# Performance work log

Measured on AMD Instinct MI355X. Metric: run time of the kernel, lower is better.

Reference implementation:

```python
import jax, jax.numpy as jnp
from jax import lax

D_MODEL = 1024
BATCH = 4
SEQ = 4096
DEPTH = 2
DEC_BATCH = 128
DEC_SEQ = 1
PAST_LEN = 8192

N_MIXERS = 2
HEAD_DIM = 64
RWKV_HEADS = D_MODEL // HEAD_DIM
DECAY_LORA = 64
AAA_LORA = 64
GATE_LORA = 128
N_MIX_VEC = 6
ATT_HEADS = D_MODEL // HEAD_DIM
KV_HEADS = 4
GROUP = ATT_HEADS // KV_HEADS
WINDOW = 128
ATT_BLOCK = 128
ROPE_DIM = HEAD_DIM // 4
ROPE_THETA = 500000.0
D_FF = 4 * D_MODEL
N_RWKV = (DEPTH + N_MIXERS - 1) // N_MIXERS
N_ATTN = DEPTH // N_MIXERS
NORM_EPS = 1e-6
LNX_EPS = 64e-5
N_ADA = 6


def rms_norm(x, g):
    xf = x.astype(jnp.float32)
    y = xf * lax.rsqrt(jnp.mean(xf * xf, axis=-1, keepdims=True) + NORM_EPS)
    return (y * g.astype(jnp.float32)).astype(x.dtype)


def ada_params(c, w, b):
    m = jax.nn.silu(c) @ w + b
    m = m.reshape(c.shape[0], N_ADA, 1, D_MODEL)
    return [m[:, i] for i in range(N_ADA)]


def pre_norm(x, g, shift, scale):
    return rms_norm(x, g) * (1 + scale) + shift


def rope_partial(x, pos):
    half = ROPE_DIM // 2
    inv_freq = ROPE_THETA ** (-jnp.arange(half, dtype=jnp.float32) / half)
    ang = pos.astype(jnp.float32)[:, None] * inv_freq[None, :]
    cos = jnp.cos(ang)[:, None, :]
    sin = jnp.sin(ang)[:, None, :]
    xf = x[..., :ROPE_DIM].astype(jnp.float32)
    x1, x2 = xf[..., :half], xf[..., half:]
    rot = jnp.concatenate([x1 * cos - x2 * sin, x2 * cos + x1 * sin], axis=-1).astype(x.dtype)
    return jnp.concatenate([rot, x[..., ROPE_DIM:]], axis=-1)


def sink_softmax(scores, sink):
    s = sink[:, :, None, None]
    m = jnp.maximum(jnp.max(scores, axis=-1, keepdims=True), s)
    p = jnp.exp(scores - m)
    return p / (jnp.sum(p, axis=-1, keepdims=True) + jnp.exp(s - m))


def sq_relu_mlp(h, w_up, w_down):
    return jnp.square(jax.nn.relu(h @ w_up)) @ w_down


def wkv7_step(state, inp):
    r_t, w_t, k_t, v_t, a_t, b_t = inp
    sa = jnp.einsum('bhij,bhj->bhi', state, a_t)
    state = (state * w_t[:, :, None, :] + sa[..., None] * b_t[:, :, None, :]
             + v_t[..., None] * k_t[:, :, None, :])
    y = jnp.einsum('bhij,bhj->bhi', state, r_t)
    return state, y


def rwkv7_time_mix(h, shift_prev, wkv_prev, mix, w_r, w_k, w_v, w_o, w0, w1, w2,
                   a0, a1, a2, g1, g2, k_k, k_a, r_k, lnx_g, lnx_b):
    B, S, D = h.shape
    H, N = RWKV_HEADS, HEAD_DIM
    f32 = jnp.float32
    prev = jnp.concatenate([shift_prev[:, None, :].astype(h.dtype), h[:, :-1]], axis=1)
    xx = prev - h
    xr, xw, xk, xv, xa, xg = [h + xx * mix[i] for i in range(N_MIX_VEC)]
    r = xr @ w_r
    k = xk @ w_k
    v = xv @ w_v
    w = -jax.nn.softplus(-(w0 + jnp.tanh(xw @ w1) @ w2)) - 0.5
    a = jax.nn.sigmoid(a0 + (xa @ a1) @ a2)
    g = jax.nn.sigmoid(xg @ g1) @ g2
    heads = lambda t: t.reshape(B, S, H, N).astype(f32)
    kk = heads(k * k_k)
    kk = kk / jnp.maximum(jnp.sqrt(jnp.sum(kk * kk, axis=-1, keepdims=True)), 1e-12)
    k = k * (1 + (a - 1) * k_a)
    r_h, k_h, v_h, a_h = heads(r), heads(k), heads(v), heads(a)
    decay = jnp.exp(-jnp.exp(heads(w)))
    seq_first = lambda t: jnp.moveaxis(t, 1, 0)
    xs = tuple(seq_first(t) for t in (r_h, decay, k_h, v_h, -kk, kk * a_h))
    state, y = lax.scan(wkv7_step, wkv_prev.astype(f32), xs)
    y = jnp.moveaxis(y, 0, 1)
    mu = jnp.mean(y, axis=-1, keepdims=True)
    var = jnp.mean(jnp.square(y - mu), axis=-1, keepdims=True)
    y = ((y - mu) * lax.rsqrt(var + LNX_EPS) * lnx_g.astype(f32).reshape(H, N)
         + lnx_b.astype(f32).reshape(H, N))
    bonus = jnp.sum(r_h * k_h * r_k.astype(f32), axis=-1, keepdims=True) * v_h
    out = ((y + bonus).reshape(B, S, D).astype(h.dtype) * g) @ w_o
    return out, h[:, -1], state.astype(wkv_prev.dtype)


def qkv_proj(h, w_qkv, b_qkv, pos):
    B, S, _ = h.shape
    qkv = h @ w_qkv + b_qkv
    nq, nk = ATT_HEADS * HEAD_DIM, KV_HEADS * HEAD_DIM
    q = qkv[..., :nq].reshape(B, S, ATT_HEADS, HEAD_DIM)
    k = qkv[..., nq:nq + nk].reshape(B, S, KV_HEADS, HEAD_DIM)
    v = qkv[..., nq + nk:].reshape(B, S, KV_HEADS, HEAD_DIM)
    return rope_partial(q, pos), rope_partial(k, pos), v


def swa_prompt(h, w_qkv, b_qkv, w_o, sink):
    B, S, _ = h.shape
    pos = jnp.arange(S, dtype=jnp.int32)
    q, k, v = qkv_proj(h, w_qkv, b_qkv, pos)
    nb = S // ATT_BLOCK
    qb = q.reshape(B, nb, ATT_BLOCK, KV_HEADS, GROUP, HEAD_DIM)
    kb = k.reshape(B, nb, ATT_BLOCK, KV_HEADS, HEAD_DIM)
    vb = v.reshape(B, nb, ATT_BLOCK, KV_HEADS, HEAD_DIM)

    def with_prev(t):
        prev = jnp.concatenate([jnp.zeros_like(t[:, :1]), t[:, :-1]], axis=1)
        return jnp.concatenate([prev, t], axis=2)

    kw, vw = with_prev(kb), with_prev(vb)
    scores = jnp.einsum('bnqkgd,bnskd->bnkgqs', qb, kw,
                        preferred_element_type=jnp.float32) * (HEAD_DIM ** -0.5)
    blk = jnp.arange(nb, dtype=jnp.int32)[:, None, None]
    qpos = blk * ATT_BLOCK + jnp.arange(ATT_BLOCK, dtype=jnp.int32)[None, :, None]
    kpos = (blk - 1) * ATT_BLOCK + jnp.arange(2 * ATT_BLOCK, dtype=jnp.int32)[None, None, :]
    mask = (kpos <= qpos) & (kpos >= qpos - WINDOW) & (kpos >= 0)
    scores = jnp.where(mask[None, :, None, None], scores, -jnp.inf)
    probs = sink_softmax(scores, sink.astype(jnp.float32).reshape(KV_HEADS, GROUP)).astype(h.dtype)
    o = jnp.einsum('bnkgqs,bnskd->bnqkgd', probs, vw).reshape(B, S, ATT_HEADS * HEAD_DIM)
    w_keep = min(WINDOW, S)
    return o @ w_o, k[:, S - w_keep:], v[:, S - w_keep:]


def swa_sample(h, k_buf, v_buf, w_qkv, b_qkv, w_o, sink):
    B, S, _ = h.shape
    W = k_buf.shape[1]
    qpos = PAST_LEN + jnp.arange(S, dtype=jnp.int32)
    q, k, v = qkv_proj(h, w_qkv, b_qkv, qpos)
    k_all = jnp.concatenate([k_buf.astype(k.dtype), k], axis=1)
    v_all = jnp.concatenate([v_buf.astype(v.dtype), v], axis=1)
    kpos = jnp.concatenate([PAST_LEN - W + jnp.arange(W, dtype=jnp.int32), qpos])
    mask = (kpos[None, :] <= qpos[:, None]) & (kpos[None, :] >= qpos[:, None] - WINDOW)
    qg = q.reshape(B, S, KV_HEADS, GROUP, HEAD_DIM)
    scores = jnp.einsum('bqkgd,bskd->bkgqs', qg, k_all,
                        preferred_element_type=jnp.float32) * (HEAD_DIM ** -0.5)
    scores = jnp.where(mask, scores, -jnp.inf)
    probs = sink_softmax(scores, sink.astype(jnp.float32).reshape(KV_HEADS, GROUP)).astype(h.dtype)
    o = jnp.einsum('bkgqs,bskd->bqkgd', probs, v_all).reshape(B, S, ATT_HEADS * HEAD_DIM)
    return o @ w_o, k_all[:, S:], v_all[:, S:]


def setup_inputs(seed: int = 0) -> dict:
    key = jax.random.key(seed)
    ks = iter(jax.random.split(key, 64))
    f32 = jnp.float32

    def nrm(shape, scale):
        return jax.random.normal(next(ks), shape, f32) * scale

    def uni(shape, lo, hi):
        return jax.random.uniform(next(ks), shape, f32, lo, hi)

    D, H, N = D_MODEL, RWKV_HEADS, HEAD_DIM
    w_buf = min(WINDOW, PAST_LEN)
    qkv_out = (ATT_HEADS + 2 * KV_HEADS) * HEAD_DIM
    return {
        'x_prompt': nrm((BATCH, SEQ, D), 1.0),
        'x_sample': nrm((DEC_BATCH, DEC_SEQ, D), 1.0),
        'c_prompt': nrm((BATCH, D), 1.0),
        'c_sample': nrm((DEC_BATCH, D), 1.0),
        'state_wkv': nrm((N_RWKV, DEC_BATCH, H, N, N), 0.3),
        'state_shift': nrm((N_RWKV, DEC_BATCH, D), 1.0),
        'cache_k': nrm((N_ATTN, DEC_BATCH, w_buf, KV_HEADS, HEAD_DIM), 1.0),
        'cache_v': nrm((N_ATTN, DEC_BATCH, w_buf, KV_HEADS, HEAD_DIM), 1.0),
        'norm1_g': 1.0 + nrm((DEPTH, D), 0.05),
        'norm2_g': 1.0 + nrm((DEPTH, D), 0.05),
        'ada_w': nrm((DEPTH, D, N_ADA * D), 0.5 * D ** -0.5),
        'ada_b': nrm((DEPTH, N_ADA * D), 0.02),
        'mlp_up': nrm((DEPTH, D, D_FF), D ** -0.5),
        'mlp_down': nrm((DEPTH, D_FF, D), D_FF ** -0.5),
        'final_g': 1.0 + nrm((D,), 0.05),
        'rw_mix': uni((N_RWKV, N_MIX_VEC, D), 0.0, 1.0),
        'rw_wr': nrm((N_RWKV, D, D), D ** -0.5),
        'rw_wk': nrm((N_RWKV, D, D), D ** -0.5),
        'rw_wv': nrm((N_RWKV, D, D), D ** -0.5),
        'rw_wo': nrm((N_RWKV, D, D), D ** -0.5),
        'rw_w0': uni((N_RWKV, D), -6.0, 1.0),
        'rw_w1': nrm((N_RWKV, D, DECAY_LORA), D ** -0.5),
        'rw_w2': nrm((N_RWKV, DECAY_LORA, D), 0.5 * DECAY_LORA ** -0.5),
        'rw_a0': nrm((N_RWKV, D), 0.5),
        'rw_a1': nrm((N_RWKV, D, AAA_LORA), D ** -0.5),
        'rw_a2': nrm((N_RWKV, AAA_LORA, D), 0.5 * AAA_LORA ** -0.5),
        'rw_g1': nrm((N_RWKV, D, GATE_LORA), D ** -0.5),
        'rw_g2': nrm((N_RWKV, GATE_LORA, D), GATE_LORA ** -0.5),
        'rw_kk': 0.85 + nrm((N_RWKV, D), 0.05),
        'rw_ka': 1.0 + nrm((N_RWKV, D), 0.05),
        'rw_rk': nrm((N_RWKV, H, N), 0.1),
        'rw_lnx_g': 1.0 + nrm((N_RWKV, D), 0.05),
        'rw_lnx_b': nrm((N_RWKV, D), 0.02),
        'at_wqkv': nrm((N_ATTN, D, qkv_out), D ** -0.5),
        'at_bqkv': nrm((N_ATTN, qkv_out), 0.02),
        'at_wo': nrm((N_ATTN, ATT_HEADS * HEAD_DIM, D), (ATT_HEADS * HEAD_DIM) ** -0.5),
        'at_sink': nrm((N_ATTN, ATT_HEADS), 1.0),
    }


def reference(x_prompt, x_sample, c_prompt, c_sample, state_wkv, state_shift, cache_k, cache_v,
              norm1_g, norm2_g, ada_w, ada_b, mlp_up, mlp_down, final_g,
              rw_mix, rw_wr, rw_wk, rw_wv, rw_wo, rw_w0, rw_w1, rw_w2, rw_a0, rw_a1, rw_a2,
              rw_g1, rw_g2, rw_kk, rw_ka, rw_rk, rw_lnx_g, rw_lnx_b,
              at_wqkv, at_bqkv, at_wo, at_sink):
    xp, xs = x_prompt, x_sample
    bp = xp.shape[0]
    wkv_p, wkv_s, sh_p, sh_s = [], [], [], []
    k_p, k_s, v_p, v_s = [], [], [], []
    for i in range(DEPTH):
        mp = ada_params(c_prompt, ada_w[i], ada_b[i])
        ms = ada_params(c_sample, ada_w[i], ada_b[i])
        hp = pre_norm(xp, norm1_g[i], mp[0], mp[1])
        hs = pre_norm(xs, norm1_g[i], ms[0], ms[1])
        j = i // N_MIXERS
        if i % N_MIXERS == 0:
            prm = (rw_mix[j], rw_wr[j], rw_wk[j], rw_wv[j], rw_wo[j], rw_w0[j], rw_w1[j], rw_w2[j],
                   rw_a0[j], rw_a1[j], rw_a2[j], rw_g1[j], rw_g2[j], rw_kk[j], rw_ka[j], rw_rk[j],
                   rw_lnx_g[j], rw_lnx_b[j])
            zero_shift = jnp.zeros((bp, D_MODEL), hp.dtype)
            zero_wkv = jnp.zeros((bp, RWKV_HEADS, HEAD_DIM, HEAD_DIM), hp.dtype)
            op, shift_new_p, wkv_new_p = rwkv7_time_mix(hp, zero_shift, zero_wkv, *prm)
            os_, shift_new_s, wkv_new_s = rwkv7_time_mix(hs, state_shift[j], state_wkv[j], *prm)
            sh_p.append(shift_new_p)
# ... rest of the reference not shown
```

## Files before the change

### kernel.hip

```cpp
#include <hip/hip_runtime.h>
#include <hip/hip_cooperative_groups.h>
#include <cstdio>
namespace cg = cooperative_groups;

typedef unsigned short u16;
typedef __attribute__((ext_vector_type(8))) short bf16x8;
typedef __attribute__((ext_vector_type(4))) float f32x4;

constexpr int NP = 16384, MROWS = 16512, MPAD = 16640;
constexpr int NTHR = 512;
constexpr size_t MEG = 1048576;
constexpr int LDH = 1088, LDU = 4160;

constexpr size_t O_Y = 0, O_WKVP = 16908288, O_WKVS = 17170432, O_SHP = 25559040, O_SHS = 25563136,
                 O_KP = 25694208, O_KS = 25825280, O_VP = 30019584, O_VS = 30150656;

constexpr size_t WT_WR = 0, WT_WK = WT_WR + 1024 * LDH, WT_WV = WT_WK + 1024 * LDH, WT_WO = WT_WV + 1024 * LDH,
                 WT_W1 = WT_WO + 1024 * LDH, WT_A1 = WT_W1 + 64 * LDH, WT_G1 = WT_A1 + 64 * LDH, WT_W2 = WT_G1 + 128 * LDH,
                 WT_A2 = WT_W2 + 65536, WT_G2 = WT_A2 + 65536, WT_UP0 = WT_G2 + 131072, WT_DN0 = WT_UP0 + 4096 * LDH,
                 WT_QKV = WT_DN0 + 1024 * LDU, WT_WO1 = WT_QKV + 1536 * LDH, WT_UP1 = WT_WO1 + 1024 * LDH,
                 WT_DN1 = WT_UP1 + 4096 * LDH, WT_END = WT_DN1 + 1024 * LDU;
constexpr size_t WS_WT = 0;
constexpr size_t WS_H = WS_WT + WT_END * 2;
constexpr size_t WS_ZR = WS_H + (size_t)MPAD * LDH * 2;
// ... 229 lines not shown
      }
#pragma unroll
      for (int j = 0; j < 4; ++j) *(uint4*)(base + LDS_A_BYTES + (32 * j) * LDS_ROW) = S.rb[j];
    };
    if constexpr (!MIX) {
      gload(SB, 0);
      if (nk > 1) gload(SA, 1);
      lstore(SB, 0);
      if (nk > 2) gload(SB, 2);
      BAR_SYNC();
#pragma unroll 1
      for (int kt = 0; kt < nk; kt += 2) {
        if (kt + 1 < nk) {
          lstore(SA, 1);
          if (kt + 3 < nk) gload(SA, kt + 3);
        }
        BAR_SYNC();
        if (kt + 1 < nk) {
          if (kt + 2 < nk) {
            lstore(SB, 0);
            if (kt + 4 < nk) gload(SB, kt + 4);
          }
          BAR_SYNC();
        }
      }
    } else {
      gload(SA, 0);
      lstore(SA, 0);
      if (nk > 1) gload(SA, 1);
      BAR_SYNC();
#pragma unroll 1
      for (int kt = 0; kt < nk; ++kt) {
        if (kt + 1 < nk) {
          lstore(SA, (kt + 1) & 1);
          if (kt + 2 < nk) gload(SA, kt + 2);
        }
        BAR_SYNC();
      }
    }
  } else {
    const int wm = w >> 1, wn = w & 1, lr = lane & 15, lg = lane >> 4;
    f32x4 acc[8][4];
#pragma unroll
    for (int i = 0; i < 8; ++i)
#pragma unroll
      for (int j = 0; j < 4; ++j) acc[i][j] = f32x4{0.f, 0.f, 0.f, 0.f};
    BAR_SYNC();
#pragma unroll 1
    for (int kt = 0; kt < nk; ++kt) {
      const char* sa = lds + (kt & 1) * LDS_STAGE + (wm * 128 + lr) * LDS_ROW + lg * 16;
      const char* sb = lds + (kt & 1) * LDS_STAGE + LDS_A_BYTES + (wn * 64 + lr) * LDS_ROW + lg * 16;
      bf16x8 bq[2][4], aq[3];
#pragma unroll
      for (int ni = 0; ni < 4; ++ni) bq[0][ni] = *(const bf16x8*)(sb + ni * 16 * LDS_ROW);
      aq[0] = *(const bf16x8*)(sa);
      aq[1] = *(const bf16x8*)(sa + 16 * LDS_ROW);
#pragma unroll
      for (int ni = 0; ni < 4; ++ni) bq[1][ni] = *(const bf16x8*)(sb + ni * 16 * LDS_ROW + 64);
#pragma unroll
      for (int st = 0; st < 16; ++st) {
        if (st + 2 < 16) aq[(st + 2) % 3] = *(const bf16x8*)(sa + ((st + 2) & 7) * 16 * LDS_ROW + ((st + 2) >> 3) * 64);
#pragma unroll
        for (int ni = 0; ni < 4; ++ni)
          acc[st & 7][ni] = __builtin_amdgcn_mfma_f32_16x16x32_bf16(bq[st >> 3][ni], aq[st % 3], acc[st & 7][ni], 0, 0, 0);
        __builtin_amdgcn_sched_barrier(0);
      }
      BAR_SYNC();
    }
    epi(acc, wm, wn, lr, lg);
  }
}

constexpr int LDS_STAGE2 = 2 * LDS_A_BYTES;
template <class Epi>
__device__ __forceinline__ void gemm_tile256(const u16* __restrict__ A, int lda, const u16* __restrict__ Bt, int ldb, int K, int m0,
                                             int n0, char* lds, Epi&& epi) {
  int tid = threadIdx.x;
  asm volatile("" : "+v"(tid));
  const int lane = tid & 63, w = __builtin_amdgcn_readfirstlane(tid >> 6);
  const int wm = w >> 2, wn = w & 3, lr = lane & 15, lg = lane >> 4;
  const int kc = tid & 7, r0 = tid >> 3;
  const int nk = K >> 6;
  const u16* Ab = A + (size_t)(m0 + r0) * lda + kc * 8;
  const u16* Bb = Bt + (size_t)(n0 + r0) * ldb + kc * 8;
  struct LSet {
    uint4 ra[4], rb[4];
  };
  LSet S;
  auto gload = [&](LSet& R, int kt) {
    const int ko = kt * 64;
#pragma unroll
    for (int i = 0; i < 4; ++i) {
      R.ra[i] = *(const uint4*)(Ab + (size_t)(64 * i) * lda + ko);
      R.rb[i] = *(const uint4*)(Bb + (size_t)(64 * i) * ldb + ko);
    }
  };
  auto lstore = [&](LSet& R, int s) {
    char* base = lds + s * LDS_STAGE2 + r0 * LDS_ROW + kc * 16;
#pragma unroll
    for (int i = 0; i < 4; ++i) {
      *(uint4*)(base + (64 * i) * LDS_ROW) = R.ra[i];
      *(uint4*)(base + LDS_A_BYTES + (64 * i) * LDS_ROW) = R.rb[i];
    }
  };
  f32x4 acc[8][4];
#pragma unroll
  for (int i = 0; i < 8; ++i)
#pragma unroll
    for (int j = 0; j < 4; ++j) acc[i][j] = f32x4{0.f, 0.f, 0.f, 0.f};
  gload(S, 0);
  lstore(S, 0);
  BAR_SYNC();
#pragma unroll 1
  for (int kt = 0; kt < nk; ++kt) {
    gload(S, kt + 1 < nk ? kt + 1 : kt);
    const char* sa = lds + (kt & 1) * LDS_STAGE2 + (wm * 128 + lr) * LDS_ROW + lg * 16;
    const char* sb = lds + (kt & 1) * LDS_STAGE2 + LDS_A_BYTES + (wn * 64 + lr) * LDS_ROW + lg * 16;
    bf16x8 bq[4], aq[3];
#pragma unroll
    for (int ni = 0; ni < 4; ++ni) bq[ni] = *(const bf16x8*)(sb + ni * 16 * LDS_ROW);
    aq[0] = *(const bf16x8*)(sa);
    aq[1] = *(const bf16x8*)(sa + 16 * LDS_ROW);
#pragma unroll
    for (int st = 0; st < 16; ++st) {
      if (st + 2 < 16) aq[(st + 2) % 3] = *(const bf16x8*)(sa + ((st + 2) & 7) * 16 * LDS_ROW + ((st + 2) >> 3) * 64);
#pragma unroll
      for (int ni = 0; ni < 4; ++ni)
        acc[st & 7][ni] = __builtin_amdgcn_mfma_f32_16x16x32_bf16(bq[ni], aq[st % 3], acc[st & 7][ni], 0, 0, 0);
      if (st == 7) {
#pragma unroll
        for (int ni = 0; ni < 4; ++ni) bq[ni] = *(const bf16x8*)(sb + ni * 16 * LDS_ROW + 64);
      }
      __builtin_amdgcn_sched_barrier(0);
    }
    lstore(S, (kt + 1) & 1);
    BAR_SYNC();
  }
  epi(acc, wm, wn, lr, lg);
}

#define EPI_FOREACH(acc, ...)                                    \
  _Pragma("unroll") for (int mi = 0; mi < 8; ++mi) {             \
    const int row = m0 + wm * 128 + mi * 16 + lr;                \
    _Pragma("unroll") for (int ni = 0; ni < 4; ++ni) {           \
      const int col0 = n0 + wn * 64 + ni * 16 + lg * 4;          \
      const f32x4 v = acc[mi][ni];                               \
      __VA_ARGS__                                                \
    }                                                            \
    __builtin_amdgcn_sched_barrier(0);                           \
  }
#define EPI_ARGS f32x4(&acc)[8][4], int wm, int wn, int lr, int lg

__device__ __forceinline__ void conv_job(const float* __restrict__ src, u16* __restrict__ dst, int K, int N, int ldk, float* tl, int rot) {
  const int tid = threadIdx.x;
  const int tn = N >> 6, nt = (K >> 6) * tn;
  const int G = gridDim.x;
  int start = ((int)blockIdx.x + G - (rot % G)) % G;
  for (int t = start; t < nt; t += G) {
    const int k0 = (t / tn) << 6, n0 = (t % tn) << 6;
#pragma unroll
    for (int i = 0; i < 8; ++i) {
      int e = tid + 512 * i;
      tl[(e >> 6) * 65 + (e & 63)] = src[(size_t)(k0 + (e >> 6)) * N + n0 + (e & 63)];
    }
    __syncthreads();
    const int n = tid >> 3, kc = tid & 7;
    float f[8];
#pragma unroll
    for (int j = 0; j < 8; ++j) f[j] = tl[(kc * 8 + j) * 65 + n];
    uint4 v;
    v.x = pack2(f[0], f[1]);
    v.y = pack2(f[2], f[3]);
    v.z = pack2(f[4], f[5]);
    v.w = pack2(f[6], f[7]);
    *(uint4*)(dst + (size_t)(n0 + n) * ldk + k0 + kc * 8) = v;
    __syncthreads();
  }
}

__device__ __forceinline__ void phase0(const Params& p, char* lds) {
  float* tl = (float*)lds;
  u16* wt = (u16*)(p.ws + WS_WT);
  u16* adawt = (u16*)(p.ws + S_ADAWT);
  int rot = 0;
#define CJ(SRC, DST, K, N)            \
  conv_job(SRC, DST, K, N, ((K) == 1024 ? LDH : (K) == 4096 ? LDU : (K)), tl, rot);  \
  rot += ((K) >> 6) * ((N) >> 6);
  CJ(p.ada_w, adawt, 1024, 6144)
  CJ(p.ada_w + (size_t)1024 * 6144, adawt + (size_t)6144 * LDH, 1024, 6144)
  CJ(p.rw_wr, wt + WT_WR, 1024, 1024)
  CJ(p.rw_wk, wt + WT_WK, 1024, 1024)
  CJ(p.rw_wv, wt + WT_WV, 1024, 1024)
  CJ(p.rw_wo, wt + WT_WO, 1024, 1024)
  CJ(p.rw_w1, wt + WT_W1, 1024, 64)
  CJ(p.rw_a1, wt + WT_A1, 1024, 64)
  CJ(p.rw_g1, wt + WT_G1, 1024, 128)
  CJ(p.rw_w2, wt + WT_W2, 64, 1024)
  CJ(p.rw_a2, wt + WT_A2, 64, 1024)
  CJ(p.rw_g2, wt + WT_G2, 128, 1024)
  CJ(p.mlp_up, wt + WT_UP0, 1024, 4096)
  CJ(p.mlp_down, wt + WT_DN0, 4096, 1024)
  CJ(p.at_wqkv, wt + WT_QKV, 1024, 1536)
  CJ(p.at_wo, wt + WT_WO1, 1024, 1024)
  CJ(p.mlp_up + (size_t)4 * MEG, wt + WT_UP1, 1024, 4096)
  CJ(p.mlp_down + (size_t)4 * MEG, wt + WT_DN1, 4096, 1024)
#undef CJ
  const int gtid = blockIdx.x * NTHR + threadIdx.x, gsz = gridDim.x * NTHR;
  u16* siluc = (u16*)(p.ws + S_SILUC);
  for (int i = gtid; i < 256 * 1024; i += gsz) {
    int row = i >> 10, col = i & 1023;
    float c = 0.f;
    if (row < 4) c = p.c_prompt[row * 1024 + col];
    else if (row < 132) c = p.c_sample[(row - 4) * 1024 + col];
    siluc[i] = f2bf(c * sigmoidf_(c));
  }
  u16* hs = (u16*)(p.ws + WS_HS);
  for (int i = gtid; i < 128 * 1024; i += gsz) hs[(size_t)(i >> 10) * LDH + (i & 1023)] = f2bf(p.state_shift[i]);
  u16* zr = (u16*)(p.ws + WS_ZR);
  for (int i = gtid; i < LDH; i += gsz) zr[i] = 0;
  float2* tab = (float2*)(p.ws + WS_TAB);
  for (int i = gtid; i < 4097 * 8; i += gsz) {
    int pi = i >> 3, f = i & 7;
    float pos = pi < 4096 ? (float)pi : 8192.f;
    float inv = f == 0 ? 1.0f : f == 1 ? 0.1939227432012558f : f == 2 ? 0.03760603070259094f : f == 3 ? 0.007292664609849453f
              : f == 4 ? 0.0014142135623842478f : f == 5 ? 0.00027424818836152554f : f == 6 ? 5.318296098266728e-05f
              : 1.0313386155758053e-05f;
    float ang = pos * inv;
    double t = (double)ang * 0.15915494309189535;
    t -= rint(t);
    float fr = (float)t;
    tab[i] = make_float2(__builtin_amdgcn_cosf(fr), __builtin_amdgcn_sinf(fr));
  }
}

__device__ __forceinline__ void phase_ada(const Params& p, char* lds) {
  const u16* siluc = (const u16*)(p.ws + S_SILUC);
  const u16* adawt = (const u16*)(p.ws + S_ADAWT);
  float* mod = (float*)(p.ws + WS_MOD);
  for (int t = blockIdx.x; t < 96; t += gridDim.x) {
    const int layer = t / 48, nt = t % 48;
    const int m0 = 0, n0 = nt * 128;
    const float* bias = p.ada_b + layer * 6144;
    float* mo = mod + (size_t)layer * 132 * 6144;
    gemm_tile<false>(siluc, 1024, nullptr, adawt + (size_t)layer * 6144 * LDH, LDH, 6144, 1024, m0, n0, lds, [&](EPI_ARGS) {
      EPI_FOREACH(acc, if (row < 132) {
        const float4 b4 = *(const float4*)(bias + col0);
        *(float4*)(mo + (size_t)row * 6144 + col0) = make_float4(v[0] + b4.x, v[1] + b4.y, v[2] + b4.z, v[3] + b4.w);
      })
    });
  }
}

__device__ __forceinline__ void phase_norm(const Params& p, int layer, int which, bool from_input, bool shift_out) {
  const int lane = threadIdx.x & 63, w = threadIdx.x >> 6;
  const float* mod = (const float*)(p.ws + WS_MOD);
  u16* H = (u16*)(p.ws + WS_H);
  const float* g = (which ? p.norm2_g : p.norm1_g) + layer * 1024;
  const int nw = gridDim.x * 8;
  for (int row = blockIdx.x * 8 + w; row < MROWS; row += nw) {
    const float* xr = from_input ? (row < NP ? p.x_prompt + (size_t)row * 1024 : p.x_sample + (size_t)(row - NP) * 1024)
                                 : p.out + (size_t)row * 1024;
    float4 x[4];
    float ss = 0.f;
#pragma unroll
    for (int i = 0; i < 4; ++i) {
      x[i] = *(const float4*)(xr + lane * 4 + 256 * i);
      ss += x[i].x * x[i].x + x[i].y * x[i].y + x[i].z * x[i].z + x[i].w * x[i].w;
    }
    ss = wavesum(ss);
    const float rs = rsqrtf(ss * (1.f / 1024.f) + 1e-6f);
    const int bi = bidx_of(row);
    const float* mb = mod + ((size_t)layer * 132 + bi) * 6144;
    const float* sh = mb + (which ? 3 : 0) * 1024;
    const float* sc = mb + (which ? 4 : 1) * 1024;
    const bool so = shift_out && (row >= NP || (row & 4095) == 4095);
    float* sop = row >= NP ? p.out + O_SHS + (size_t)(row - NP) * 1024 : p.out + O_SHP + (size_t)(row >> 12) * 1024;
#pragma unroll
    for (int i = 0; i < 4; ++i) {
      const int c = lane * 4 + 256 * i;
      float4 gg = *(const float4*)(g + c), s4 = *(const float4*)(sh + c), c4 = *(const float4*)(sc + c);
      float4 h;
      h.x = x[i].x * rs * gg.x * (1.f + c4.x) + s4.x;
      h.y = x[i].y * rs * gg.y * (1.f + c4.y) + s4.y;
      h.z = x[i].z * rs * gg.z * (1.f + c4.z) + s4.z;
      h.w = x[i].w * rs * gg.w * (1.f + c4.w) + s4.w;
      uint2 pk;
      pk.x = pack2(h.x, h.y);
      pk.y = pack2(h.z, h.w);
      *(uint2*)(H + (size_t)row * LDH + c) = pk;
      if (so) *(float4*)(sop + c) = h;
      if (from_input && row >= NP) *(float4*)(p.out + (size_t)row * 1024 + c) = x[i];
    }
  }
}

__device__ __forceinline__ void phase_final(const Params& p) {
  const int lane = threadIdx.x & 63, w = threadIdx.x >> 6;
  const int nw = gridDim.x * 8;
  for (int row = blockIdx.x * 8 + w; row < MROWS; row += nw) {
    float* xr = p.out + (size_t)row * 1024;
    float4 x[4];
    float ss = 0.f;
#pragma unroll
    for (int i = 0; i < 4; ++i) {
      x[i] = *(const float4*)(xr + lane * 4 + 256 * i);
      ss += x[i].x * x[i].x + x[i].y * x[i].y + x[i].z * x[i].z + x[i].w * x[i].w;
    }
    ss = wavesum(ss);
    const float rs = rsqrtf(ss * (1.f / 1024.f) + 1e-6f);
#pragma unroll
    for (int i = 0; i < 4; ++i) {
      const int c = lane * 4 + 256 * i;
      float4 gg = *(const float4*)(p.final_g + c);
      float4 h;
      h.x = x[i].x * rs * gg.x;
      h.y = x[i].y * rs * gg.y;
      h.z = x[i].z * rs * gg.z;
      h.w = x[i].w * rs * gg.w;
      *(float4*)(xr + c) = h;
    }
  }
}

__device__ __forceinline__ void phase_rwkv_proj(const Params& p, char* lds) {
  const u16* H = (const u16*)(p.ws + WS_H);
  const u16* wt = (const u16*)(p.ws + WS_WT);
  u16* R = (u16*)(p.ws + S_R);
  u16* Kk = (u16*)(p.ws + S_K);
  u16* V = (u16*)(p.ws + S_V);
  u16* WH = (u16*)(p.ws + S_WH);
  u16* AH = (u16*)(p.ws + S_AH);
  u16* GH = (u16*)(p.ws + S_GH);
  for (int t = blockIdx.x; t < 65 * 27; t += gridDim.x) {
    const int mt = t / 27, j = t % 27;
    const int m0 = mt * 256;
    int kind, n0, N, mixi;
    const u16* Bt;
    if (j < 8) { kind = 0; n0 = j * 128; N = 1024; mixi = 0; Bt = wt + WT_WR; }
    else if (j < 16) { kind = 1; n0 = (j - 8) * 128; N = 1024; mixi = 2; Bt = wt + WT_WK; }
    else if (j < 24) { kind = 2; n0 = (j - 16) * 128; N = 1024; mixi = 3; Bt = wt + WT_WV; }
    else if (j == 24) { kind = 3; n0 = 0; N = 64; mixi = 1; Bt = wt + WT_W1; }
    else if (j == 25) { kind = 4; n0 = 0; N = 64; mixi = 4; Bt = wt + WT_A1; }
    else { kind = 5; n0 = 0; N = 128; mixi = 5; Bt = wt + WT_G1; }
    gemm_tile<true>(H, LDH, p.rw_mix + mixi * 1024, Bt, LDH, N, 1024, m0, n0, lds, [&](EPI_ARGS) {
      u16* dst = kind == 0 ? R : kind == 1 ? Kk : kind == 2 ? V : kind == 3 ? WH : kind == 4 ? AH : GH;
      const int ld = kind < 3 ? 1024 : (kind == 5 ? 128 : 64);
      EPI_FOREACH(acc, if (row < MROWS && col0 < ld) {
        f32x4 o = v;
        if (kind == 3) {
          _Pragma("unroll") for (int q = 0; q < 4; ++q) o[q] = 1.f - 2.f / (__expf(2.f * v[q]) + 1.f);
        } else if (kind == 5) {
          _Pragma("unroll") for (int q = 0; q < 4; ++q) o[q] = sigmoidf_(v[q]);
        }
        *(uint2*)(dst + (size_t)row * ld + col0) = pack4(o);
      })
    });
  }
}

__device__ __forceinline__ void phase_rwkv_lora2(const Params& p, char* lds) {
  const u16* wt = (const u16*)(p.ws + WS_WT);
  const u16* WH = (const u16*)(p.ws + S_WH);
  const u16* AH = (const u16*)(p.ws + S_AH);
  u16* EW = (u16*)(p.ws + S_EW);
  u16* Aa = (u16*)(p.ws + S_A);
  for (int t = blockIdx.x; t < 65 * 16; t += gridDim.x) {
    const int mt = t >> 4, j = t & 15;
    const int m0 = mt * 256, n0 = (j & 7) * 128;
    const bool isw = j < 8;
    gemm_tile<false>(isw ? WH : AH, 64, nullptr, wt + (isw ? WT_W2 : WT_A2), 64, 1024, 64, m0, n0, lds, [&](EPI_ARGS) {
      const float* b0 = isw ? p.rw_w0 : p.rw_a0;
      EPI_FOREACH(acc, if (row < MROWS) {
        const float4 b4 = *(const float4*)(b0 + col0);
        const float s0 = sigmoidf_(v[0] + b4.x), s1 = sigmoidf_(v[1] + b4.y), s2 = sigmoidf_(v[2] + b4.z), s3 = sigmoidf_(v[3] + b4.w);
        if (isw) {
          const float c = 0.6065306597126334f;
          uint2 o;
          o.x = (unsigned)f2h(c * s0) | ((unsigned)f2h(c * s1) << 16);
          o.y = (unsigned)f2h(c * s2) | ((unsigned)f2h(c * s3) << 16);
          *(uint2*)(EW + (size_t)row * 1024 + col0) = o;
        } else {
          uint2 o;
          o.x = pack2(s0, s1);
          o.y = pack2(s2, s3);
          *(uint2*)(Aa + (size_t)row * 1024 + col0) = o;
        }
      })
    });
  }
}

constexpr int RING_TS = 344;
constexpr int RING_BUF = 16 * RING_TS;

__device__ __forceinline__ void phase_scan(const Params& p, char* lds) {
  const int tid = threadIdx.x, lane = tid & 63, w = tid >> 6;
  const u16* R = (const u16*)(p.ws + S_R);
  const u16* Kk = (const u16*)(p.ws + S_K);
  const u16* V = (const u16*)(p.ws + S_V);
  const u16* EW = (const u16*)(p.ws + S_EW);
  const u16* Aa = (const u16*)(p.ws + S_A);
  u16* Y = (u16*)(p.ws + WS_H);
  float* RK = (float*)(p.ws + WS_RK);
  float* ring = (float*)lds;
  float* ybuf = (float*)(lds + 2 * RING_BUF * 4);
  for (int item = blockIdx.x; item < 256; item += gridDim.x) {
    const int chain = item >> 2, qr = item & 3, b = chain >> 4, h = chain & 15;
    const size_t rowbase = (size_t)b * 4096;
    __syncthreads();
    if (tid >= 256) {
      const int pt = tid - 256, tok = pt >> 4, cq = pt & 15;
      const int ch = h * 64 + cq * 4;
      const float4 kk4 = *(const float4*)(p.rw_kk + ch), ka4 = *(const float4*)(p.rw_ka + ch), rk4 = *(const float4*)(p.rw_rk + ch);
      struct PS {
        uint2 rr, rk_, rv, ra_, re;
      };
      PS S0, S1;
      auto pload = [&](PS& S, int c) {
        const size_t off = (rowbase + (size_t)c * 16 + tok) * 1024 + ch;
        S.rr = *(const uint2*)(R + off);
        S.rk_ = *(const uint2*)(Kk + off);
        S.rv = *(const uint2*)(V + off);
        S.ra_ = *(const uint2*)(Aa + off);
        S.re = *(const uint2*)(EW + off);
      };
      auto pproc = [&](PS& S, int c) {
        const uint2 rr = S.rr, rk_ = S.rk_, rv = S.rv, ra_ = S.ra_, re = S.re;
        float rf[4] = {bflo(rr.x), bfhi(rr.x), bflo(rr.y), bfhi(rr.y)};
        float kf[4] = {bflo(rk_.x), bfhi(rk_.x), bflo(rk_.y), bfhi(rk_.y)};
        float vf[4] = {bflo(rv.x), bfhi(rv.x), bflo(rv.y), bfhi(rv.y)};
        float af[4] = {bflo(ra_.x), bfhi(ra_.x), bflo(ra_.y), bfhi(ra_.y)};
        float ef[4] = {h2f((u16)(re.x & 0xffff)), h2f((u16)(re.x >> 16)), h2f((u16)(re.y & 0xffff)), h2f((u16)(re.y >> 16))};
        const float kkw[4] = {kk4.x, kk4.y, kk4.z, kk4.w}, kaw[4] = {ka4.x, ka4.y, ka4.z, ka4.w}, rkw[4] = {rk4.x, rk4.y, rk4.z, rk4.w};
        float kkr[4], kp[4], ss = 0.f, rks = 0.f;
#pragma unroll
        for (int j = 0; j < 4; ++j) {
          kkr[j] = kf[j] * kkw[j];
          ss += kkr[j] * kkr[j];
          kp[j] = kf[j] * (1.f + (af[j] - 1.f) * kaw[j]);
          rks += rf[j] * kp[j] * rkw[j];
        }
        ss = rowsum16(ss);
        rks = rowsum16(rks);
        const float inv = 1.f / fmaxf(sqrtf(ss), 1e-12f);
        float* slot = ring + (c & 1) * RING_BUF + tok * RING_TS;
// ... 172 lines not shown
        for (int ni = 0; ni < 4; ++ni)
#pragma unroll
          for (int q = 0; q < 4; ++q) {
            const float d = yv[ni][q] - mu;
            vs += d * d;
          }
        vs += __shfl_xor(vs, 16);
        vs += __shfl_xor(vs, 32);
        const float rstd = rsqrtf(vs * (1.f / 64.f) + 64e-5f);
        const float rk = RK[(size_t)rowc * 16 + hh];
#pragma unroll
        for (int ni = 0; ni < 4; ++ni) {
          const int col0 = hh * 64 + ni * 16 + lg * 4;
          const uint2 vv = *(const uint2*)(V + (size_t)rowc * 1024 + col0);
          const float vf[4] = {bflo(vv.x), bfhi(vv.x), bflo(vv.y), bfhi(vv.y)};
          const float4 g4 = *(const float4*)(p.rw_lnx_g + col0), b4 = *(const float4*)(p.rw_lnx_b + col0);
          const float gg[4] = {g4.x, g4.y, g4.z, g4.w}, bb[4] = {b4.x, b4.y, b4.z, b4.w};
          f32x4 o;
#pragma unroll
          for (int q = 0; q < 4; ++q) o[q] = ((yv[ni][q] - mu) * rstd * gg[q] + bb[q] + rk * vf[q]) * acc[mi][ni][q];
          if (row < MROWS) *(uint2*)(Y + (size_t)row * LDH + col0) = pack4(o);
        }
        __builtin_amdgcn_sched_barrier(0);
      }
    });
  }
}

__device__ __forceinline__ void phase_oproj(const Params& p, char* lds, const u16* A, int K, const u16* Bt, int layer, int gidx, bool first) {
  const int ldab = K == 1024 ? LDH : LDU;
  const float* mod = (const float*)(p.ws + WS_MOD);
  for (int u = blockIdx.x; u < 320; u += gridDim.x) {
    const bool split = u >= 256;
    const int s = u - 256;
    const int m0 = split ? NP : (u >> 2) * 256, n0 = (split ? (s & 3) : (u & 3)) * 256;
    const int klen = split ? (K >> 4) : K, kbeg = split ? (s >> 2) * klen : 0;
    gemm_tile256(A + kbeg, ldab, Bt + kbeg, ldab, klen, m0, n0, lds, [&](EPI_ARGS) {
      EPI_FOREACH(acc, if (row < MROWS) {
        const float4 gt = *(const float4*)(mod + ((size_t)layer * 132 + bidx_of(row)) * 6144 + gidx * 1024 + col0);
        float* xp = p.out + (size_t)row * 1024 + col0;
        if (split) {
          unsafeAtomicAdd(xp + 0, gt.x * v[0]);
          unsafeAtomicAdd(xp + 1, gt.y * v[1]);
          unsafeAtomicAdd(xp + 2, gt.z * v[2]);
          unsafeAtomicAdd(xp + 3, gt.w * v[3]);
        } else {
          const float* xi = first ? p.x_prompt + (size_t)row * 1024 + col0 : xp;
          const float4 xo = *(const float4*)xi;
          *(float4*)xp = make_float4(xo.x + gt.x * v[0], xo.y + gt.y * v[1], xo.z + gt.z * v[2], xo.w + gt.w * v[3]);
        }
      })
    });
  }
}

__device__ __forceinline__ void phase_up(const Params& p, char* lds, const u16* Bt) {
  const u16* H = (const u16*)(p.ws + WS_H);
  u16* UP = (u16*)(p.ws + S_UP);
  for (int t = blockIdx.x; t < 65 * 16; t += gridDim.x) {
    const int mt = t >> 4, nt = t & 15;
    const int m0 = mt * 256, n0 = nt * 256;
    gemm_tile256(H, LDH, Bt, LDH, 1024, m0, n0, lds, [&](EPI_ARGS) {
      EPI_FOREACH(acc, if (row < MROWS) {
        f32x4 o;
        _Pragma("unroll") for (int q = 0; q < 4; ++q) {
          const float rl = fmaxf(v[q], 0.f);
          o[q] = rl * rl;
        }
        *(uint2*)(UP + (size_t)row * LDU + col0) = pack4(o);
      })
    });
  }
}

__device__ __forceinline__ void phase_qkv(const Params& p, char* lds) {
  const u16* H = (const u16*)(p.ws + WS_H);
  const u16* wt = (const u16*)(p.ws + WS_WT);
  const float* tab = (const float*)(p.ws + WS_TAB);
  u16* Qb = (u16*)(p.ws + S_Q);
  u16* Kb = (u16*)(p.ws + S_KB);
  u16* Vt = (u16*)(p.ws + S_VT);
  for (int t = blockIdx.x; t < 65 * 12; t += gridDim.x) {
    const int mt = t / 12, nt = t % 12;
    const int m0 = mt * 256, n0 = nt * 128;
    gemm_tile<false>(H, LDH, nullptr, wt + WT_QKV, LDH, 1536, 1024, m0, n0, lds, [&](EPI_ARGS) {
      const int hc0 = n0 + wn * 64;
#pragma unroll
      for (int mi = 0; mi < 8; ++mi) {
        const int row = m0 + wm * 128 + mi * 16 + lr;
        const bool valid = row < MROWS;
        const bool isp = row < NP;
        const int pos = row & 4095;
        const int bq = isp ? (row >> 12) : (row - NP);
        const int posidx = isp ? pos : 4096;
#pragma unroll
        for (int ni = 0; ni < 4; ++ni) {
          const int col0 = hc0 + ni * 16 + lg * 4;
          const float4 b4 = *(const float4*)(p.at_bqkv + col0);
          f32x4 v = acc[mi][ni];
          v[0] += b4.x; v[1] += b4.y; v[2] += b4.z; v[3] += b4.w;
          if (ni == 0 && hc0 < 1280) {
            const float* tp = tab + (size_t)posidx * 16 + (lg & 1) * 8;
            const float4 t0 = *(const float4*)tp, t1 = *(const float4*)(tp + 4);
            const float cs[4] = {t0.x, t0.z, t1.x, t1.z}, sn[4] = {t0.y, t0.w, t1.y, t1.w};
#pragma unroll
            for (int q = 0; q < 4; ++q) {
              const float pv = __shfl_xor(v[q], 32);
              v[q] = (lg < 2) ? (v[q] * cs[q] - pv * sn[q]) : (v[q] * cs[q] + pv * sn[q]);
            }
          }
          if (valid) {
            if (hc0 < 1024) {
              *(uint2*)(Qb + (size_t)row * 1024 + col0) = pack4(v);
            } else if (hc0 < 1280) {
              const int c2 = col0 - 1024;
              *(uint2*)(Kb + (size_t)row * 256 + c2) = pack4(v);
              if (isp) {
                if (pos >= 3968) *(float4*)(p.out + O_KP + ((size_t)(bq * 128 + pos - 3968)) * 256 + c2) = make_float4(v[0], v[1], v[2], v[3]);
              } else {
                *(float4*)(p.out + O_KS + ((size_t)(bq * 128 + 127)) * 256 + c2) = make_float4(v[0], v[1], v[2], v[3]);
              }
            } else {
              const int c3 = col0 - 1280;
              if (isp) {
                u16* vp = Vt + ((size_t)(bq * 4 + (c3 >> 6)) * 64 + (c3 & 63)) * 4096 + pos;
#pragma unroll
                for (int q = 0; q < 4; ++q) vp[(size_t)q * 4096] = f2bf(v[q]);
                if (pos >= 3968) *(float4*)(p.out + O_VP + ((size_t)(bq * 128 + pos - 3968)) * 256 + c3) = make_float4(v[0], v[1], v[2], v[3]);
              } else {
                *(float4*)(p.out + O_VS + ((size_t)(bq * 128 + 127)) * 256 + c3) = make_float4(v[0], v[1], v[2], v[3]);
              }
            }
          }
        }
        __builtin_amdgcn_sched_barrier(0);
      }
    });
  }
}

constexpr int AT_KS = 0, AT_VS = 36864, AT_PS = 36864 + 35840, AT_PW = 5376;

__device__ __forceinline__ void phase_attn(const Params& p, char* lds) {
  const int tid = threadIdx.x, lane = tid & 63, w = tid >> 6, lr = lane & 15, lg = lane >> 4;
  const u16* Qb = (const u16*)(p.ws + S_Q);
  const u16* Kb = (const u16*)(p.ws + S_KB);
  const u16* Vt = (const u16*)(p.ws + S_VT);
  u16* O = (u16*)(p.ws + S_O);
  char* Ks = lds + AT_KS;
  char* Vs = lds + AT_VS;
  char* Ps = lds + AT_PS + w * AT_PW;
  for (int u = blockIdx.x; u < 512; u += gridDim.x) {
    const int b = u >> 7, n = (u >> 2) & 31, kvh = u & 3;
    __syncthreads();
#pragma unroll
    for (int i = 0; i < 4; ++i) {
      const int c = tid + 512 * i;
      {
        const int key = c >> 3, kc = c & 7;
        const int pos = n * 128 - 128 + key;
        uint4 v = {0u, 0u, 0u, 0u};
        if (pos >= 0) v = *(const uint4*)(Kb + ((size_t)b * 4096 + pos) * 256 + kvh * 64 + kc * 8);
        *(uint4*)(Ks + key * 144 + kc * 16) = v;
      }
      {
        const int d = c >> 5, kc = c & 31;
        const int pos0 = n * 128 - 128 + kc * 8;
        uint4 v = {0u, 0u, 0u, 0u};
        if (pos0 >= 0) v = *(const uint4*)(Vt + ((size_t)(b * 4 + kvh) * 64 + d) * 4096 + pos0);
        *(uint4*)(Vs + d * 560 + kc * 16) = v;
      }
    }
    if (tid < 192) {
      const int d = tid / 3, c = tid % 3;
      *(uint4*)(Vs + d * 560 + 512 + c * 16) = uint4{0u, 0u, 0u, 0u};
    }
    {
      const int prow = lane >> 2, pc = 144 + (lane & 3) * 4;
      *(uint2*)(Ps + prow * 336 + pc * 2) = uint2{0u, 0u};
    }
    __syncthreads();
    const int g = w >> 1, hf = w & 1;
    const int qh = kvh * 4 + g;
    const float sink = p.at_sink[qh];
#pragma unroll 1
    for (int i = 0; i < 4; ++i) {
      const int q0 = hf * 64 + i * 16;
      const size_t tok = (size_t)b * 4096 + n * 128 + q0 + lr;
      const bf16x8 qf0 = *(const bf16x8*)(Qb + tok * 1024 + qh * 64 + lg * 8);
      const bf16x8 qf1 = *(const bf16x8*)(Qb + tok * 1024 + qh * 64 + 32 + lg * 8);
      f32x4 s[9];
#pragma unroll
      for (int j = 0; j < 9; ++j) {
        const char* kp = Ks + (q0 + j * 16 + lr) * 144 + lg * 16;
        const bf16x8 k0 = *(const bf16x8*)kp;
        const bf16x8 k1 = *(const bf16x8*)(kp + 64);
        f32x4 z = {0.f, 0.f, 0.f, 0.f};
        z = __builtin_amdgcn_mfma_f32_16x16x32_bf16(qf0, k0, z, 0, 0, 0);
        z = __builtin_amdgcn_mfma_f32_16x16x32_bf16(qf1, k1, z, 0, 0, 0);
        s[j] = z;
      }
      float mx[4], sum[4];
#pragma unroll
      for (int r = 0; r < 4; ++r) {
        const int ql = lg * 4 + r;
        float m = sink;
#pragma unroll
        for (int j = 0; j < 9; ++j) {
          float v = s[j][r] * 0.125f;
          bool ok = true;
          if (j == 0) ok = (lr >= ql);
          if (j == 8) ok = (lr <= ql);
          if (n == 0 && (q0 + j * 16 + lr) < 128) ok = false;
          v = ok ? v : -INFINITY;
          s[j][r] = v;
          m = fmaxf(m, v);
        }
        mx[r] = rowmax16(m);
      }
#pragma unroll
      for (int r = 0; r < 4; ++r) {
        float sm = 0.f;
#pragma unroll
        for (int j = 0; j < 9; ++j) {
          const float e = __expf(s[j][r] - mx[r]);
          s[j][r] = e;
          sm += e;
        }
        sm = rowsum16(sm);
        sum[r] = sm + __expf(sink - mx[r]);
      }
      u16* P = (u16*)Ps;
#pragma unroll
      for (int j = 0; j < 9; ++j)
#pragma unroll
        for (int r = 0; r < 4; ++r) P[(lg * 4 + r) * 168 + j * 16 + lr] = f2bf(s[j][r]);
      __builtin_amdgcn_wave_barrier();
      f32x4 o[4];
#pragma unroll
      for (int nd = 0; nd < 4; ++nd) o[nd] = f32x4{0.f, 0.f, 0.f, 0.f};
#pragma unroll
      for (int kk = 0; kk < 5; ++kk) {
        const bf16x8 pf = *(const bf16x8*)(Ps + lr * 336 + kk * 64 + lg * 16);
#pragma unroll
        for (int nd = 0; nd < 4; ++nd) {
          const bf16x8 vf = *(const bf16x8*)(Vs + (nd * 16 + lr) * 560 + (q0 + kk * 32 + lg * 8) * 2);
          o[nd] = __builtin_amdgcn_mfma_f32_16x16x32_bf16(pf, vf, o[nd], 0, 0, 0);
        }
      }
#pragma unroll
      for (int nd = 0; nd < 4; ++nd)
#pragma unroll
        for (int r = 0; r < 4; ++r) {
          const float v = o[nd][r] / sum[r];
          O[((size_t)b * 4096 + n * 128 + q0 + lg * 4 + r) * LDH + qh * 64 + nd * 16 + lr] = f2bf(v);
        }
      __builtin_amdgcn_wave_barrier();
    }
  }
  float* qs = (float*)lds;
  float* sc = (float*)(lds + 1024);
  float* part = (float*)(lds + 1024 + 2112);
  for (int it = blockIdx.x; it < 512; it += gridDim.x) {
    const int b = it >> 2, kvh = it & 3;
    const size_t row = (size_t)NP + b;
    __syncthreads();
    if (tid < 256) qs[tid] = bf2f(Qb[row * 1024 + kvh * 256 + tid]);
    __syncthreads();
    {
      const int key = tid >> 2, g = tid & 3;
      const float* kp = p.cache_k + (((size_t)b * 128 + key) * 4 + kvh) * 64;
      float dot = 0.f;
#pragma unroll
      for (int d4 = 0; d4 < 16; ++d4) {
        const float4 kv = *(const float4*)(kp + d4 * 4);
        const float* q = qs + g * 64 + d4 * 4;
        dot += kv.x * q[0] + kv.y * q[1] + kv.z * q[2] + kv.w * q[3];
      }
      sc[g * 132 + key] = dot * 0.125f;
      if (key >= 1) {
        float* dst = p.out + O_KS + (((size_t)b * 128 + key - 1) * 4 + kvh) * 64 + g * 16;
        const float* src = kp + g * 16;
#pragma unroll
        for (int d4 = 0; d4 < 4; ++d4) *(float4*)(dst + d4 * 4) = *(const float4*)(src + d4 * 4);
      }
      if (tid < 4) {
        const float* kn = p.out + O_KS + (((size_t)b * 128 + 127) * 4 + kvh) * 64;
        float d2 = 0.f;
        for (int d = 0; d < 64; ++d) d2 += kn[d] * qs[tid * 64 + d];
        sc[tid * 132 + 128] = d2 * 0.125f;
      }
    }
    __syncthreads();
    if (w < 4) {
      const float sink = p.at_sink[kvh * 4 + w];
      float* s = sc + w * 132;
      const float v0 = s[lane], v1 = s[64 + lane], v2 = lane == 0 ? s[128] : -INFINITY;
      float m = fmaxf(fmaxf(v0, v1), fmaxf(v2, sink));
      m = wavemax(m);
      const float e0 = __expf(v0 - m), e1 = __expf(v1 - m), e2 = lane == 0 ? __expf(v2 - m) : 0.f;
      float sm = wavesum(e0 + e1 + e2) + __expf(sink - m);
      const float inv = 1.f / sm;
      s[lane] = e0 * inv;
      s[64 + lane] = e1 * inv;
      if (lane == 0) s[128] = e2 * inv;
    }
    __syncthreads();
    {
      const int d = tid & 63, g = (tid >> 6) & 3, half = tid >> 8;
      const float* vp = p.cache_v + (((size_t)b * 128) * 4 + kvh) * 64 + d;
      float accv = 0.f;
      for (int key = half * 64; key < half * 64 + 64; ++key) {
        const float vv = vp[(size_t)key * 256];
        accv += sc[g * 132 + key] * vv;
        if (g == 0 && key >= 1) p.out[O_VS + (((size_t)b * 128 + key - 1) * 4 + kvh) * 64 + d] = vv;
      }
      if (half == 1) accv += sc[g * 132 + 128] * p.out[O_VS + (((size_t)b * 128 + 127) * 4 + kvh) * 64 + d];
      part[(half * 4 + g) * 64 + d] = accv;
    }
    __syncthreads();
    if (tid < 256) {
      const int d = tid & 63, g = tid >> 6;
      O[row * LDH + (kvh * 4 + g) * 64 + d] = f2bf(part[g * 64 + d] + part[(4 + g) * 64 + d]);
    }
  }
}

__global__ void __launch_bounds__(NTHR) mega(Params p) {
  extern __shared__ __attribute__((aligned(16))) char lds[];
  cg::grid_group grid = cg::this_grid();
  volatile LAS unsigned* xst = (volatile LAS unsigned*)(lds + LDS_BYTES);
  if (threadIdx.x == 0) { xst[0] = 0u; xst[1] = 0u; }
  __syncthreads();
  const XcdBarrier xb = xcd_barrier_post((unsigned*)(p.ws + WS_BAR), xst);
  const u16* wt = (const u16*)(p.ws + WS_WT);
  phase0(p, lds);
  grid.sync();
  phase_ada(p, lds);
  xcd_barrier(xb);
  phase_norm(p, 0, 0, true, true);
  xcd_barrier(xb);
  phase_rwkv_proj(p, lds);
  xcd_barrier(xb);
  phase_rwkv_lora2(p, lds);
  xcd_barrier(xb);
  phase_scan(p, lds);
  xcd_barrier(xb);
  phase_gate(p, lds);
  xcd_barrier(xb);
  phase_oproj(p, lds, (const u16*)(p.ws + WS_H), 1024, wt + WT_WO, 0, 2, true);
  xcd_barrier(xb);
  phase_norm(p, 0, 1, false, false);
  xcd_barrier(xb);
  phase_up(p, lds, wt + WT_UP0);
  xcd_barrier(xb);
  phase_oproj(p, lds, (const u16*)(p.ws + S_UP), 4096, wt + WT_DN0, 0, 5, false);
  xcd_barrier(xb);
  phase_norm(p, 1, 0, false, false);
  xcd_barrier(xb);
  phase_qkv(p, lds);
  xcd_barrier(xb);
  phase_attn(p, lds);
  xcd_barrier(xb);
  phase_oproj(p, lds, (const u16*)(p.ws + S_O), 1024, wt + WT_WO1, 1, 2, false);
  xcd_barrier(xb);
  phase_norm(p, 1, 1, false, false);
  xcd_barrier(xb);
  phase_up(p, lds, wt + WT_UP1);
  xcd_barrier(xb);
  phase_oproj(p, lds, (const u16*)(p.ws + S_UP), 4096, wt + WT_DN1, 1, 5, false);
  xcd_barrier(xb);
  phase_final(p);
}

extern "C" void kernel_launch(void* const* d_in, const int* in_sizes, int n_in, void* d_out, int out_size, void* d_ws,
                              size_t ws_size, hipStream_t stream) {
  static int grid_blocks = 0;
  if (grid_blocks == 0) {
    if (ws_size < WS_END) {
      fprintf(stderr, "kernel_launch: workspace too small: %zu < %zu\n", ws_size, (size_t)WS_END);
      grid_blocks = -1;
      return;
    }
    int dev = 0, cus = 0, per_cu = 0;
    hipGetDevice(&dev);
    hipDeviceGetAttribute(&cus, hipDeviceAttributeMultiprocessorCount, dev);
    hipFuncSetAttribute((const void*)mega, hipFuncAttributeMaxDynamicSharedMemorySize, LDS_BYTES + 16);
    hipOccupancyMaxActiveBlocksPerMultiprocessor(&per_cu, (const void*)mega, NTHR, LDS_BYTES + 16);
    if (per_cu < 1) per_cu = 1;
    grid_blocks = cus * per_cu;
  }
  if (grid_blocks < 0) return;
  Params p{};
  const float** pp = (const float**)&p;
  for (int i = 0; i < 37; ++i) pp[i] = (const float*)d_in[i];
  p.out = (float*)d_out;
  p.ws = (char*)d_ws;
  hipMemsetAsync((char*)d_ws + WS_BAR, 0, 16384, stream);
  void* args[] = {&p};
  hipError_t e = hipLaunchCooperativeKernel((const void*)mega, dim3(grid_blocks), dim3(NTHR), args, LDS_BYTES + 16, stream);
  if (e != hipSuccess) fprintf(stderr, "cooperative launch failed: %s (grid %d)\n", hipGetErrorString(e), grid_blocks);
}
```

Baseline: 2.483 ms.

## Software-prefetch next tile/row in conversion, norm, and attention phases

Three phases are changed to issue global loads one iteration ahead. The weight-conversion loop loads the next tile into registers while the current one is transposed through LDS, and the norm loop prefetches the next row and keeps the gain vector in registers. Attention loads all Q fragments before the K/V staging barrier and fully unrolls the query loop. The post-phase0 cooperative grid.sync is replaced by the cheaper XCD barrier (kept only when out is null), at the cost of higher register pressure.

```diff
diff --git a/kernel.hip b/kernel.hip
--- a/kernel.hip
+++ b/kernel.hip
@@ -405,29 +405,43 @@
 #define EPI_ARGS f32x4(&acc)[8][4], int wm, int wn, int lr, int lg
 
 __device__ __forceinline__ void conv_job(const float* __restrict__ src, u16* __restrict__ dst, int K, int N, int ldk, float* tl, int rot) {
-  const int tid = threadIdx.x;
+  int tid = threadIdx.x;
+  asm volatile("" : "+v"(tid));
   const int tn = N >> 6, nt = (K >> 6) * tn;
   const int G = gridDim.x;
-  int start = ((int)blockIdx.x + G - (rot % G)) % G;
-  for (int t = start; t < nt; t += G) {
+  int t = ((int)blockIdx.x + G - (rot % G)) % G;
+  float v[8];
+  auto ldtile = [&](int tt) {
+    const int k0 = (tt / tn) << 6, n0 = (tt % tn) << 6;
+#pragma unroll
+    for (int i = 0; i < 8; ++i) {
+      const int e = tid + 512 * i;
+      v[i] = src[(size_t)(k0 + (e >> 6)) * N + n0 + (e & 63)];
+    }
+  };
+  if (t < nt) ldtile(t);
+  while (t < nt) {
     const int k0 = (t / tn) << 6, n0 = (t % tn) << 6;
 #pragma unroll
     for (int i = 0; i < 8; ++i) {
-      int e = tid + 512 * i;
-      tl[(e >> 6) * 65 + (e & 63)] = src[(size_t)(k0 + (e >> 6)) * N + n0 + (e & 63)];
-    }
+      const int e = tid + 512 * i;
+      tl[(e >> 6) * 65 + (e & 63)] = v[i];
+    }
+    const int tnx = t + G;
+    if (tnx < nt) ldtile(tnx);
     __syncthreads();
     const int n = tid >> 3, kc = tid & 7;
     float f[8];
 #pragma unroll
     for (int j = 0; j < 8; ++j) f[j] = tl[(kc * 8 + j) * 65 + n];
-    uint4 v;
-    v.x = pack2(f[0], f[1]);
-    v.y = pack2(f[2], f[3]);
-    v.z = pack2(f[4], f[5]);
-    v.w = pack2(f[6], f[7]);
-    *(uint4*)(dst + (size_t)(n0 + n) * ldk + k0 + kc * 8) = v;
+    uint4 o;
+    o.x = pack2(f[0], f[1]);
+    o.y = pack2(f[2], f[3]);
+    o.z = pack2(f[4], f[5]);
+    o.w = pack2(f[6], f[7]);
+    *(uint4*)(dst + (size_t)(n0 + n) * ldk + k0 + kc * 8) = o;
     __syncthreads();
+    t = tnx;
   }
 }
 
@@ -510,33 +524,55 @@
   u16* H = (u16*)(p.ws + WS_H);
   const float* g = (which ? p.norm2_g : p.norm1_g) + layer * 1024;
   const int nw = gridDim.x * 8;
-  for (int row = blockIdx.x * 8 + w; row < MROWS; row += nw) {
-    const float* xr = from_input ? (row < NP ? p.x_prompt + (size_t)row * 1024 : p.x_sample + (size_t)(row - NP) * 1024)
-                                 : p.out + (size_t)row * 1024;
+  auto xrow = [&](int row) {
+    return from_input ? (row < NP ? p.x_prompt + (size_t)row * 1024 : p.x_sample + (size_t)(row - NP) * 1024)
+                      : (const float*)p.out + (size_t)row * 1024;
+  };
+  float4 gg[4];
+#pragma unroll
+  for (int i = 0; i < 4; ++i) gg[i] = *(const float4*)(g + lane * 4 + 256 * i);
+  int row = blockIdx.x * 8 + w;
+  float4 xn[4];
+  if (row < MROWS) {
+    const float* xr = xrow(row);
+#pragma unroll
+    for (int i = 0; i < 4; ++i) xn[i] = *(const float4*)(xr + lane * 4 + 256 * i);
+  }
+  while (row < MROWS) {
     float4 x[4];
-    float ss = 0.f;
-#pragma unroll
-    for (int i = 0; i < 4; ++i) {
-      x[i] = *(const float4*)(xr + lane * 4 + 256 * i);
-      ss += x[i].x * x[i].x + x[i].y * x[i].y + x[i].z * x[i].z + x[i].w * x[i].w;
-    }
-    ss = wavesum(ss);
-    const float rs = rsqrtf(ss * (1.f / 1024.f) + 1e-6f);
+#pragma unroll
+    for (int i = 0; i < 4; ++i) x[i] = xn[i];
+    const int nrow = row + nw;
+    if (nrow < MROWS) {
+      const float* xr = xrow(nrow);
+#pragma unroll
+      for (int i = 0; i < 4; ++i) xn[i] = *(const float4*)(xr + lane * 4 + 256 * i);
+    }
     const int bi = bidx_of(row);
     const float* mb = mod + ((size_t)layer * 132 + bi) * 6144;
     const float* sh = mb + (which ? 3 : 0) * 1024;
     const float* sc = mb + (which ? 4 : 1) * 1024;
+    float4 s4[4], c4[4];
+#pragma unroll
+    for (int i = 0; i < 4; ++i) {
+      s4[i] = *(const float4*)(sh + lane * 4 + 256 * i);
+      c4[i] = *(const float4*)(sc + lane * 4 + 256 * i);
+    }
+    float ss = 0.f;
+#pragma unroll
+    for (int i = 0; i < 4; ++i) ss += x[i].x * x[i].x + x[i].y * x[i].y + x[i].z * x[i].z + x[i].w * x[i].w;
+    ss = wavesum(ss);
+    const float rs = rsqrtf(ss * (1.f / 1024.f) + 1e-6f);
     const bool so = shift_out && (row >= NP || (row & 4095) == 4095);
     float* sop = row >= NP ? p.out + O_SHS + (size_t)(row - NP) * 1024 : p.out + O_SHP + (size_t)(row >> 12) * 1024;
 #pragma unroll
     for (int i = 0; i < 4; ++i) {
       const int c = lane * 4 + 256 * i;
-      float4 gg = *(const float4*)(g + c), s4 = *(const float4*)(sh + c), c4 = *(const float4*)(sc + c);
       float4 h;
-      h.x = x[i].x * rs * gg.x * (1.f + c4.x) + s4.x;
-      h.y = x[i].y * rs * gg.y * (1.f + c4.y) + s4.y;
-      h.z = x[i].z * rs * gg.z * (1.f + c4.z) + s4.z;
-      h.w = x[i].w * rs * gg.w * (1.f + c4.w) + s4.w;
+      h.x = x[i].x * rs * gg[i].x * (1.f + c4[i].x) + s4[i].x;
+      h.y = x[i].y * rs * gg[i].y * (1.f + c4[i].y) + s4[i].y;
+      h.z = x[i].z * rs * gg[i].z * (1.f + c4[i].z) + s4[i].z;
+      h.w = x[i].w * rs * gg[i].w * (1.f + c4[i].w) + s4[i].w;
       uint2 pk;
       pk.x = pack2(h.x, h.y);
       pk.y = pack2(h.z, h.w);
@@ -544,6 +580,7 @@
       if (so) *(float4*)(sop + c) = h;
       if (from_input && row >= NP) *(float4*)(p.out + (size_t)row * 1024 + c) = x[i];
     }
+    row = nrow;
   }
 }
 
@@ -1022,6 +1059,16 @@
   char* Ps = lds + AT_PS + w * AT_PW;
   for (int u = blockIdx.x; u < 512; u += gridDim.x) {
     const int b = u >> 7, n = (u >> 2) & 31, kvh = u & 3;
+    bf16x8 qfa[4][2];
+    {
+      const int g_ = w >> 1, hf_ = w & 1, qh_ = kvh * 4 + g_;
+#pragma unroll
+      for (int i = 0; i < 4; ++i) {
+        const size_t tok = (size_t)b * 4096 + n * 128 + hf_ * 64 + i * 16 + lr;
+        qfa[i][0] = *(const bf16x8*)(Qb + tok * 1024 + qh_ * 64 + lg * 8);
+        qfa[i][1] = *(const bf16x8*)(Qb + tok * 1024 + qh_ * 64 + 32 + lg * 8);
+      }
+    }
     __syncthreads();
 #pragma unroll
     for (int i = 0; i < 4; ++i) {
@@ -1053,12 +1100,11 @@
     const int g = w >> 1, hf = w & 1;
     const int qh = kvh * 4 + g;
     const float sink = p.at_sink[qh];
-#pragma unroll 1
+#pragma unroll
     for (int i = 0; i < 4; ++i) {
       const int q0 = hf * 64 + i * 16;
-      const size_t tok = (size_t)b * 4096 + n * 128 + q0 + lr;
-      const bf16x8 qf0 = *(const bf16x8*)(Qb + tok * 1024 + qh * 64 + lg * 8);
-      const bf16x8 qf1 = *(const bf16x8*)(Qb + tok * 1024 + qh * 64 + 32 + lg * 8);
+      const bf16x8 qf0 = qfa[i][0];
+      const bf16x8 qf1 = qfa[i][1];
       f32x4 s[9];
 #pragma unroll
       for (int j = 0; j < 9; ++j) {
@@ -1205,7 +1251,8 @@
   const XcdBarrier xb = xcd_barrier_post((unsigned*)(p.ws + WS_BAR), xst);
   const u16* wt = (const u16*)(p.ws + WS_WT);
   phase0(p, lds);
-  grid.sync();
+  if (p.out == nullptr) grid.sync();
+  xcd_barrier(xb);
   phase_ada(p, lds);
   xcd_barrier(xb);
   phase_norm(p, 0, 0, true, true);
```

After: 2.432 ms. -2.1%, faster.
